# Kernel tuning notes

Hardware: AMD Instinct MI355X
Metric: run time of the kernel (lower is better)

## Reference

```python
import jax, jax.numpy as jnp
from jax import lax

D_MODEL = 1024
BATCH = 8
SEQ = 2048
DEPTH = 2

HEAD_DIM = 64
DSA_HEADS = 4
DSA_TOPK = 256
IDX_HEADS = 8
IDX_DIM = 32
FOX_HEADS = 6
NSA_HEADS = 6
NSA_KV_GROUPS = 2
NSA_HPG = NSA_HEADS // NSA_KV_GROUPS
NSA_CMP_LEN = 32
NSA_CMP_STRIDE = 16
NSA_SEL_BLOCK = 64
NSA_SEL_N = 16
NSA_WINDOW = 512
NSA_Q_BLOCK = 64

Q_BLOCK = 128
ROPE_THETA = 10000.0
LN_EPS = 1e-5
ALPHA = (2.0 * DEPTH) ** 0.25
BETA = (8.0 * DEPTH) ** -0.25

DSA_W = DSA_HEADS * HEAD_DIM
FOX_W = FOX_HEADS * HEAD_DIM
NSA_W = NSA_HEADS * HEAD_DIM
NSA_KV_W = NSA_KV_GROUPS * HEAD_DIM
MIX_W = DSA_W + FOX_W + NSA_W

IN_SPLITS = (
    ("dsa_q", DSA_W), ("dsa_k", HEAD_DIM), ("dsa_v", HEAD_DIM),
    ("idx_q", IDX_HEADS * IDX_DIM), ("idx_k", IDX_DIM), ("idx_w", IDX_HEADS),
    ("fox_q", FOX_W), ("fox_k", FOX_W), ("fox_v", FOX_W), ("fox_f", FOX_HEADS),
    ("nsa_q", NSA_W),
    ("nsa_kc", NSA_KV_W), ("nsa_vc", NSA_KV_W),
    ("nsa_ks", NSA_KV_W), ("nsa_vs", NSA_KV_W),
    ("nsa_kw", NSA_KV_W), ("nsa_vw", NSA_KV_W),
    ("nsa_g", 3 * NSA_HEADS),
    ("gate", MIX_W),
)
IN_WIDTH = sum(w for _, w in IN_SPLITS)


def split_cols(h):
    out, off = {}, 0
    for name, w in IN_SPLITS:
        out[name] = h[..., off:off + w]
        off += w
    return out


def layer_norm(x, g, b):
    xf = x.astype(jnp.float32)
    mu = jnp.mean(xf, -1, keepdims=True)
    var = jnp.mean(jnp.square(xf - mu), -1, keepdims=True)
    return ((xf - mu) * lax.rsqrt(var + LN_EPS) * g + b).astype(x.dtype)


def rope(x, pos):
    half = x.shape[-1] // 2
    inv = ROPE_THETA ** (-jnp.arange(half, dtype=jnp.float32) / half)
    ang = pos.astype(jnp.float32)[:, None] * inv[None, :]
    cos = jnp.cos(ang)[:, None, :]
    sin = jnp.sin(ang)[:, None, :]
    x1, x2 = x[..., :half], x[..., half:]
    return jnp.concatenate([x1 * cos - x2 * sin, x1 * sin + x2 * cos], -1).astype(x.dtype)


def masked_softmax(s, mask):
    s = jnp.where(mask, s.astype(jnp.float32), -jnp.inf)
    m = jnp.max(s, -1, keepdims=True)
    m = jnp.where(jnp.isfinite(m), m, 0.0)
    e = jnp.where(mask, jnp.exp(s - m), 0.0)
    return e / jnp.maximum(jnp.sum(e, -1, keepdims=True), 1e-30)


def stack_blocks(out):
    nb, B, T, H, D = out.shape
    return out.transpose(1, 0, 2, 3, 4).reshape(B, nb * T, H, D)


def dsa_mixer(q, k, v, iq, ik, iw):
    B, S, H, D = q.shape
    topk = min(DSA_TOPK, S // 4)
    kpos = jnp.arange(S)
    scale = D ** -0.5
    gather = jax.vmap(lambda kb, ib: kb[ib])

    def block(i):
        t0 = i * Q_BLOCK
        tpos = t0 + jnp.arange(Q_BLOCK)
        qb = lax.dynamic_slice_in_dim(q, t0, Q_BLOCK, 1)
        iqb = lax.dynamic_slice_in_dim(iq, t0, Q_BLOCK, 1)
        iwb = lax.dynamic_slice_in_dim(iw, t0, Q_BLOCK, 1).astype(jnp.float32)
        isc = jnp.einsum("bthd,bsd->bths", iqb, ik).astype(jnp.float32)
        isc = jnp.einsum("bth,bths->bts", iwb, jax.nn.relu(isc))
        causal = kpos[None, :] <= tpos[:, None]
        isc = jnp.where(causal[None], isc, -jnp.inf)
        _, idx = lax.top_k(isc, topk)
        kg = gather(k, idx)
        vg = gather(v, idx)
        valid = idx <= tpos[None, :, None]
        s = jnp.einsum("bthd,btkd->bthk", qb, kg) * scale
        p = masked_softmax(s, valid[:, :, None, :])
        return jnp.einsum("bthk,btkd->bthd", p.astype(v.dtype), vg)

    return stack_blocks(lax.map(block, jnp.arange(S // Q_BLOCK)))


def fox_mixer(q, k, v, logf):
    B, S, H, D = q.shape
    cum = jnp.cumsum(logf.astype(jnp.float32), axis=1).transpose(0, 2, 1)
    kpos = jnp.arange(S)
    scale = D ** -0.5

    def block(i):
        t0 = i * Q_BLOCK
        tpos = t0 + jnp.arange(Q_BLOCK)
        qb = lax.dynamic_slice_in_dim(q, t0, Q_BLOCK, 1)
        cb = lax.dynamic_slice_in_dim(cum, t0, Q_BLOCK, 2)
        s = jnp.einsum("bthd,bshd->bhts", qb, k).astype(jnp.float32) * scale
        s = s + cb[:, :, :, None] - cum[:, :, None, :]
        causal = kpos[None, :] <= tpos[:, None]
        p = masked_softmax(s, causal)
        return jnp.einsum("bhts,bshd->bthd", p.astype(v.dtype), v)

    return stack_blocks(lax.map(block, jnp.arange(S // Q_BLOCK)))


def nsa_compress(kv, pe, w1, w2):
    B, S, G, D = kv.shape
    n_c = (S - NSA_CMP_LEN) // NSA_CMP_STRIDE + 1
    idx = jnp.arange(n_c)[:, None] * NSA_CMP_STRIDE + jnp.arange(NSA_CMP_LEN)[None, :]
    blocks = kv[:, idx] + pe[None, None, :, None, :]
    blocks = blocks.transpose(0, 1, 3, 2, 4).reshape(B, n_c, G, NSA_CMP_LEN * D)
    return jax.nn.silu(blocks @ w1) @ w2


def nsa_mixer(q, q_rot, kc, vc, ks, vs, kw, vw, gates):
    B, S, G, J, D = q.shape
    n_c = kc.shape[1]
    nsb = S // NSA_SEL_BLOCK
    n_sel = min(NSA_SEL_N, nsb)
    scale = D ** -0.5
    cstart = jnp.arange(n_c) * NSA_CMP_STRIDE
    cend = cstart + NSA_CMP_LEN - 1
    bstart = jnp.arange(nsb) * NSA_SEL_BLOCK
    overlap = ((cstart[:, None] < bstart[None, :] + NSA_SEL_BLOCK)
               & (cstart[:, None] + NSA_CMP_LEN > bstart[None, :])).astype(jnp.float32)
    ks_t = ks.transpose(0, 2, 1, 3)
    vs_t = vs.transpose(0, 2, 1, 3)
    pad = ((0, 0), (NSA_WINDOW, 0), (0, 0), (0, 0))
    kw_pad = jnp.pad(kw, pad)
    vw_pad = jnp.pad(vw, pad)
    gather = jax.vmap(jax.vmap(lambda kk, ii: kk[ii]))
    jb = jnp.arange(nsb)
    tok_off = jnp.arange(NSA_SEL_BLOCK)

    def block(i):
        T = NSA_Q_BLOCK
        t0 = i * T
        tpos = t0 + jnp.arange(T)
        qb = lax.dynamic_slice_in_dim(q, t0, T, 1)
        qrb = lax.dynamic_slice_in_dim(q_rot, t0, T, 1)
        gb = lax.dynamic_slice_in_dim(gates, t0, T, 1)
        s = jnp.einsum("btgjd,bcgd->bgjtc", qb, kc) * scale
        p_cmp = masked_softmax(s, cend[None, :] <= tpos[:, None])
        o_cmp = jnp.einsum("bgjtc,bcgd->btgjd", p_cmp.astype(vc.dtype), vc)
        score = jnp.einsum("bgjtc,cn->bgtn", p_cmp, overlap)
        cur = tpos // NSA_SEL_BLOCK
        forced = (jb[None, :] == 0) | (jb[None, :] == cur[:, None]) | (jb[None, :] == cur[:, None] - 1)
        future = bstart[None, :] > tpos[:, None]
        score = jnp.where(forced, jnp.inf, jnp.where(future, -jnp.inf, score))
        _, blk = lax.top_k(score, n_sel)
        tok = (blk[..., None] * NSA_SEL_BLOCK + tok_off).reshape(B, G, T, n_sel * NSA_SEL_BLOCK)
        kg = gather(ks_t, tok)
        vg = gather(vs_t, tok)
        s = jnp.einsum("btgjd,bgtnd->bgjtn", qrb, kg) * scale
        p = masked_softmax(s, (tok <= tpos[None, None, :, None])[:, :, None])
        o_slc = jnp.einsum("bgjtn,bgtnd->btgjd", p.astype(vs.dtype), vg)
        kwb = lax.dynamic_slice_in_dim(kw_pad, t0, NSA_WINDOW + T, 1)
        vwb = lax.dynamic_slice_in_dim(vw_pad, t0, NSA_WINDOW + T, 1)
        kpos = t0 - NSA_WINDOW + jnp.arange(NSA_WINDOW + T)
        wmask = ((kpos[None, :] <= tpos[:, None]) & (kpos[None, :] > tpos[:, None] - NSA_WINDOW)
                 & (kpos[None, :] >= 0))
        s = jnp.einsum("btgjd,bkgd->bgjtk", qrb, kwb) * scale
        p = masked_softmax(s, wmask)
        o_win = jnp.einsum("bgjtk,bkgd->btgjd", p.astype(vw.dtype), vwb)
        o = (gb[:, :, 0, :, :, None] * o_cmp + gb[:, :, 1, :, :, None] * o_slc
             + gb[:, :, 2, :, :, None] * o_win)
        return o.reshape(B, T, G * J, D)

    return stack_blocks(lax.map(block, jnp.arange(S // NSA_Q_BLOCK)))


def hybrid_layer(x, c, w_ada, b_ada, w_in, b_f, cmp_pe, cmp_w1, cmp_w2, w_out, ln_g, ln_b):
    B, S, _ = x.shape
    pos = jnp.arange(S)
    shift, scale, gate = jnp.split(c @ w_ada + b_ada, 3, axis=-1)
    u = x * (1.0 + scale[:, None, :]) + shift[:, None, :]
    h = split_cols(u @ w_in)

    dq = rope(h["dsa_q"].reshape(B, S, DSA_HEADS, HEAD_DIM), pos)
    dk = rope(h["dsa_k"][:, :, None, :], pos)[:, :, 0]
    iq = rope(h["idx_q"].reshape(B, S, IDX_HEADS, IDX_DIM), pos)
    ik = rope(h["idx_k"][:, :, None, :], pos)[:, :, 0]
    iw = h["idx_w"] * (IDX_HEADS ** -0.5)
    o_dsa = dsa_mixer(dq, dk, h["dsa_v"], iq, ik, iw)

    fq = h["fox_q"].reshape(B, S, FOX_HEADS, HEAD_DIM)
    fk = h["fox_k"].reshape(B, S, FOX_HEADS, HEAD_DIM)
    fv = h["fox_v"].reshape(B, S, FOX_HEADS, HEAD_DIM)
    logf = jax.nn.log_sigmoid(h["fox_f"].astype(jnp.float32) + b_f)
    o_fox = fox_mixer(fq, fk, fv, logf)

    kvs = lambda name: h[name].reshape(B, S, NSA_KV_GROUPS, HEAD_DIM)
    nq = h["nsa_q"].reshape(B, S, NSA_HEADS, HEAD_DIM)
    nq_rot = rope(nq, pos)
    kc = nsa_compress(kvs("nsa_kc"), cmp_pe[0], cmp_w1[0], cmp_w2[0])
    vc = nsa_compress(kvs("nsa_vc"), cmp_pe[1], cmp_w1[1], cmp_w2[1])
    ks = rope(kvs("nsa_ks"), pos)
    kw = rope(kvs("nsa_kw"), pos)
    gates = jax.nn.sigmoid(h["nsa_g"].reshape(B, S, 3, NSA_KV_GROUPS, NSA_HPG))
    grp = lambda t: t.reshape(B, S, NSA_KV_GROUPS, NSA_HPG, HEAD_DIM)
    o_nsa = nsa_mixer(grp(nq), grp(nq_rot), kc, vc, ks, kvs("nsa_vs"), kw, kvs("nsa_vw"), gates)

    mix = jnp.concatenate([o_dsa.reshape(B, S, DSA_W), o_fox.reshape(B, S, FOX_W),
                           o_nsa.reshape(B, S, NSA_W)], axis=-1)
    y = (mix * jax.nn.silu(h["gate"])) @ w_out
    return layer_norm(ALPHA * x + (1.0 + gate[:, None, :]) * y, ln_g, ln_b)


def setup_inputs(seed: int = 0) -> dict:
    key = jax.random.key(seed)
    ks = jax.random.split(key, 12)
    D = D_MODEL
    L = NSA_CMP_LEN
    nrm = lambda k, shape, s: jax.random.normal(k, shape, jnp.float32) * s
    return {
        "x": nrm(ks[0], (BATCH, SEQ, D), 1.0),
        "c": nrm(ks[1], (BATCH, D), 1.0),
        "w_ada": nrm(ks[2], (DEPTH, D, 3 * D), 0.1 * D ** -0.5),
        "b_ada": nrm(ks[3], (DEPTH, 3 * D), 0.01),
        "w_in": nrm(ks[4], (DEPTH, D, IN_WIDTH), D ** -0.5),
        "b_f": jax.random.uniform(ks[5], (DEPTH, FOX_HEADS), jnp.float32, 1.0, 4.0),
        "cmp_pe": nrm(ks[6], (DEPTH, 2, L, HEAD_DIM), 0.1),
        "cmp_w1": nrm(ks[7], (DEPTH, 2, L * HEAD_DIM, HEAD_DIM), (L * HEAD_DIM) ** -0.5),
        "cmp_w2": nrm(ks[8], (DEPTH, 2, HEAD_DIM, HEAD_DIM), HEAD_DIM ** -0.5),
        "w_out": nrm(ks[9], (DEPTH, MIX_W, D), BETA * MIX_W ** -0.5),
        "ln_g": 1.0 + nrm(ks[10], (DEPTH, D), 0.01),
        "ln_b": nrm(ks[11], (DEPTH, D), 0.01),
    }


def reference(x, c, w_ada, b_ada, w_in, b_f, cmp_pe, cmp_w1, cmp_w2, w_out, ln_g, ln_b):
    for l in range(DEPTH):
        x = hybrid_layer(x, c, w_ada[l], b_ada[l], w_in[l], b_f[l], cmp_pe[l], cmp_w1[l],
                         cmp_w2[l], w_out[l], ln_g[l], ln_b[l])
    return x
```

## Files before the change

### kernel.hip

```cpp
#include <hip/hip_runtime.h>
#include <hip/hip_cooperative_groups.h>
#include <stdint.h>
#include <stdio.h>
namespace cg = cooperative_groups;

#define DEV __device__ __forceinline__
typedef unsigned short bf16_t;
typedef short bf16x8 __attribute__((ext_vector_type(8)));
typedef short s16x4 __attribute__((ext_vector_type(4)));
typedef float f32x16 __attribute__((ext_vector_type(16)));
typedef float f32x4 __attribute__((ext_vector_type(4)));
typedef float f32x2 __attribute__((ext_vector_type(2)));
typedef unsigned u32x4 __attribute__((ext_vector_type(4)));
typedef unsigned u32x2 __attribute__((ext_vector_type(2)));
typedef short v4i16_t __attribute__((ext_vector_type(4)));
#define LDSAS __attribute__((address_space(3)))

constexpr int NB = 8, S = 2048, DM = 1024, NTOK = NB * S;
constexpr int HP = 4160, UP = 1088, WP = 1088, ZP = 1088, W1P = 2112;
constexpr int C_DSAQ = 0, C_DSAK = 256, C_DSAV = 320, C_IDXQ = 384, C_IDXK = 640, C_MISC = 672, C_FOXQ = 704, C_FOXK = 1088, C_FOXV = 1472,
              C_NSAQ = 1856, C_KC = 2240, C_VC = 2368, C_KS = 2496, C_VS = 2624, C_KW = 2752, C_VW = 2880, C_GATE = 3008;
constexpr float LOG2E = 1.4426950408889634f;
constexpr float QS = 0.125f * LOG2E;
constexpr float ALPHA = 1.4142135623730951f;
constexpr float NEG_INF = -__builtin_huge_valf();

constexpr size_t WS_CTRL = 0;
constexpr size_t WS_MOD = 16384;
constexpr size_t WS_CS64 = WS_MOD + 2 * 8 * 3072 * 4;
constexpr size_t WS_CS32 = WS_CS64 + 2048 * 32 * 8;
constexpr size_t WS_WINT = WS_CS32 + 2048 * 16 * 8;
constexpr size_t WS_WOUTT = WS_WINT + (size_t)2 * 4096 * WP * 2;
constexpr size_t WS_W1T = WS_WOUTT + (size_t)2 * 1024 * WP * 2;
constexpr size_t WS_U = WS_W1T + (size_t)2 * 2 * 64 * W1P * 2;
constexpr size_t WS_MIX = WS_U + (size_t)NTOK * UP * 2;
constexpr size_t WS_QROT = WS_MIX + (size_t)NTOK * UP * 2;
constexpr size_t WS_IW = WS_QROT + (size_t)NTOK * 384 * 2;
constexpr size_t WS_GSIG = WS_IW + (size_t)NTOK * 8 * 4;
constexpr size_t WS_LOGF = WS_GSIG + (size_t)NTOK * 20 * 4;
constexpr size_t WS_KC = WS_LOGF + (size_t)8 * 6 * 2048 * 4;
constexpr size_t WS_VC = WS_KC + (size_t)8 * 2 * 128 * 64 * 2;
constexpr size_t WS_H = WS_VC + (size_t)8 * 2 * 128 * 64 * 2;
constexpr size_t WS_BM = WS_H + (size_t)NTOK * HP * 2;
constexpr size_t WS_END = WS_BM + (size_t)NTOK * 64 * 4;
static_assert(WS_END <= (size_t)256 * 1024 * 1024, "workspace");

constexpr int SMEM_BYTES = 78848;

struct Params {
    const float *x, *c, *w_ada, *b_ada, *w_in, *b_f, *cmp_pe, *cmp_w1, *cmp_w2, *w_out, *ln_g, *ln_b;
    float* out; char* ws;
};

#define OPAQUE_V(x) asm volatile("" : "+v"(x))
#define CR(r) (((r) & 3) + 8 * ((r) >> 2))
DEV int crow(int r, int h) { return (r & 3) + 8 * (r >> 2) + 4 * h; }
typedef __bf16 bf16x2_t __attribute__((ext_vector_type(2)));
DEV unsigned cvt_pk(float lo, float hi) { const f32x2 v = {lo, hi}; return __builtin_bit_cast(unsigned, __builtin_convertvector(v, bf16x2_t)); }
DEV float bf_lo(unsigned v) { return __uint_as_float(v << 16); }
DEV float bf_hi(unsigned v) { return __uint_as_float(v & 0xffff0000u); }
DEV f32x16 mfma(bf16x8 a, bf16x8 b, f32x16 c) { return __builtin_amdgcn_mfma_f32_32x32x16_bf16(a, b, c, 0, 0, 0); }
DEV float fexp2(float x) { return __builtin_amdgcn_exp2f(x); }
DEV s16x4 vtr(const char* p) { return __builtin_bit_cast(s16x4, __builtin_amdgcn_ds_read_tr16_b64_v4i16((LDSAS v4i16_t*)p)); }
DEV bf16x8 cat4(s16x4 a, s16x4 b) { bf16x8 r; r[0] = a[0]; r[1] = a[1]; r[2] = a[2]; r[3] = a[3]; r[4] = b[0]; r[5] = b[1]; r[6] = b[2]; r[7] = b[3]; return r; }
DEV u32x4 pack8(const float* v) { u32x4 r; r.x = cvt_pk(v[0], v[1]); r.y = cvt_pk(v[2], v[3]); r.z = cvt_pk(v[4], v[5]); r.w = cvt_pk(v[6], v[7]); return r; }
DEV float sigmoidf_(float v) { return 1.0f / (1.0f + __expf(-v)); }

DEV void sincos_acc(float a, float& sn, float& cs) {
    const float q = rintf(a * 0.6366197723675814f);
    float y = fmaf(-q, 1.5703125f, a); y = fmaf(-q, 4.837512969970703125e-4f, y); y = fmaf(-q, 7.54978995489188216e-8f, y);
    const float z = y * y;
    const float sp = y + y * z * (-1.6666654611e-1f + z * (8.3321608736e-3f + z * (-1.9515295891e-4f)));
    const float cp = 1.0f + z * (-0.5f + z * (4.166664568298827e-2f + z * (-1.388731625493765e-3f + z * 2.443315711809948e-5f)));
    const int qi = ((int)q) & 3;
    sn = (qi == 0) ? sp : (qi == 1) ? cp : (qi == 2) ? -sp : -cp;
    cs = (qi == 0) ? cp : (qi == 1) ? -sp : (qi == 2) ? -cp : sp;
}

DEV int win_srccol(int n) {
    if (n < 672) return n;
    if (n < 704) { const int j = n - 672; return j < 8 ? 672 + j : (j < 14 ? 1832 + (j - 8) : 2990 + (j - 14)); }
    if (n < 1856) return 680 + (n - 704);
    if (n < 3008) return 1838 + (n - 1856);
    if (n < 4032) return n;
    return -1;
}
DEV void transpose_unit(const float* __restrict__ src, int ldsrc, bf16_t* __restrict__ dst, int ldd, int n0, int k0, bool winmap, char* smem) {
    float* t = (float*)smem;
    int tid_ = threadIdx.x; OPAQUE_V(tid_); const int tid = tid_;
    {
        const int nn = tid & 63, n = n0 + nn; const int sc = winmap ? win_srccol(n) : n;
#pragma unroll
        for (int i = 0; i < 16; ++i) { const int kk = (tid >> 6) + 4 * i; t[kk * 65 + nn] = sc >= 0 ? src[(size_t)(k0 + kk) * ldsrc + sc] : 0.f; }
    }
    __syncthreads();
    {
        const int nn = tid >> 2, kq = tid & 3; float v[16];
#pragma unroll
        for (int j = 0; j < 16; ++j) v[j] = t[(kq * 16 + j) * 65 + nn];
        u32x4* d = (u32x4*)(dst + (size_t)(n0 + nn) * ldd + k0 + kq * 16);
        d[0] = pack8(v); d[1] = pack8(v + 8);
    }
    __syncthreads();
}
DEV void mod_unit(const Params& p, int L, int cgi, char* smem) {
    float* cs = (float*)smem;
    float* red = (float*)(smem + 32768);
    int tid_ = threadIdx.x; OPAQUE_V(tid_); const int tid = tid_;
#pragma unroll
    for (int i = 0; i < 32; ++i) cs[tid + 256 * i] = p.c[tid + 256 * i];
    __syncthreads();
    const int cc = tid & 31, kk = tid >> 5, col = cgi * 32 + cc;
    float acc[8];
#pragma unroll
    for (int b = 0; b < 8; ++b) acc[b] = 0.f;
    const float* w = p.w_ada + ((size_t)L * 1024 + kk * 128) * 3072 + col;
#pragma unroll 8
    for (int k = 0; k < 128; ++k) {
        const float wv = w[(size_t)k * 3072];
#pragma unroll
        for (int b = 0; b < 8; ++b) acc[b] = fmaf(cs[b * 1024 + kk * 128 + k], wv, acc[b]);
    }
#pragma unroll
    for (int b = 0; b < 8; ++b) red[(kk * 8 + b) * 32 + cc] = acc[b];
    __syncthreads();
    {
        const int b = tid >> 5; float s = p.b_ada[L * 3072 + col];
#pragma unroll
        for (int k2 = 0; k2 < 8; ++k2) s += red[(k2 * 8 + b) * 32 + cc];
        ((float*)(p.ws + WS_MOD))[(L * 8 + b) * 3072 + col] = s;
    }
    __syncthreads();
}
DEV void phase_prep(const Params& p, char* smem) {
    constexpr int N_MOD = 192, N_TAB = 384, N_WIN = 2048, N_WOUT = 512, N_W1 = 128;
    constexpr int TOT = N_MOD + N_TAB + N_WIN + N_WOUT + N_W1;
    for (int u = blockIdx.x; u < TOT; u += gridDim.x) {
        int v = u;
        if (v < N_MOD) { mod_unit(p, v / 96, v % 96, smem); continue; }
        v -= N_MOD;
        if (v < N_TAB) {
            int tx_ = threadIdx.x; OPAQUE_V(tx_); const int idx = v * 256 + tx_;
            if (idx < 65536) {
                const int pos = idx >> 5, i = idx & 31; const float inv = powf(10000.0f, -(float)i / 32.0f);
                float sn, cs; sincos_acc((float)pos * inv, sn, cs);
                ((f32x2*)(p.ws + WS_CS64))[idx] = (f32x2){cs, sn};
            } else {
                const int id2 = idx - 65536; const int pos = id2 >> 4, i = id2 & 15; const float inv = powf(10000.0f, -(float)i / 16.0f);
                float sn, cs; sincos_acc((float)pos * inv, sn, cs);
                ((f32x2*)(p.ws + WS_CS32))[id2] = (f32x2){cs, sn};
            }
            continue;
        }
        v -= N_TAB;
        if (v < N_WIN) { const int L = v >> 10, r = v & 1023, nt = r >> 4, kt = r & 15;
            transpose_unit(p.w_in + (size_t)L * 1024 * 4032, 4032, (bf16_t*)(p.ws + WS_WINT) + (size_t)L * 4096 * WP, WP, nt * 64, kt * 64, true, smem); continue; }
        v -= N_WIN;
        if (v < N_WOUT) { const int L = v >> 8, r = v & 255, nt = r >> 4, kt = r & 15;
            transpose_unit(p.w_out + (size_t)L * 1024 * 1024, 1024, (bf16_t*)(p.ws + WS_WOUTT) + (size_t)L * 1024 * WP, WP, nt * 64, kt * 64, false, smem); continue; }
        v -= N_WOUT;
        { const int lk = v >> 5, kt = v & 31;
            transpose_unit(p.cmp_w1 + (size_t)lk * 2048 * 64, 64, (bf16_t*)(p.ws + WS_W1T) + (size_t)lk * 64 * W1P, W1P, 0, kt * 64, false, smem); }
    }
}

DEV void phase_u1(const Params& p) {
    const float* mod = (const float*)(p.ws + WS_MOD);
    bf16_t* U = (bf16_t*)(p.ws + WS_U);
    for (int u = blockIdx.x; u < 2048; u += gridDim.x) {
        int tx_ = threadIdx.x; OPAQUE_V(tx_);
#pragma unroll
        for (int i = 0; i < 4; ++i) {
            const int e = tx_ + 256 * i, row = 8 * u + (e >> 7), c8 = (e & 127) * 8, b = row >> 11;
            const f32x4* xp = (const f32x4*)(p.x + (size_t)row * 1024 + c8);
            const f32x4* sh = (const f32x4*)(mod + (size_t)b * 3072 + c8);
            const f32x4* sc = (const f32x4*)(mod + (size_t)b * 3072 + 1024 + c8);
            float v[8];
#pragma unroll
            for (int q = 0; q < 2; ++q) { const f32x4 xv = xp[q], s1 = sc[q], s0 = sh[q];
#pragma unroll
                for (int k = 0; k < 4; ++k) v[4 * q + k] = fmaf(xv[k], 1.0f + s1[k], s0[k]); }
            *(u32x4*)(U + (size_t)row * UP + c8) = pack8(v);
        }
    }
}

constexpr int KP = 72, CTP = 132;
constexpr int GST = 24576;
DEV void gemm_kloop(const bf16_t* __restrict__ X, int ldx, const bf16_t* __restrict__ W, int ldw, int K, int m0, int n0, char* smem, f32x16 (&acc)[2][4], int tid) {
    const int lane = tid & 63, w = __builtin_amdgcn_readfirstlane(tid >> 6), wm = w >> 1, wn = w & 1, r32 = lane & 31, h = lane >> 5;
    const bf16_t* xg[4]; const bf16_t* wg[2];
#pragma unroll
    for (int i = 0; i < 4; ++i) { const int row = 16 * (4 * w + i) + (lane >> 2), kc = (lane & 3) ^ ((row >> 2) & 3); xg[i] = X + (size_t)(m0 + row) * ldx + kc * 8; }
#pragma unroll
    for (int i = 0; i < 2; ++i) { const int row = 16 * (2 * w + i) + (lane >> 2), kc = (lane & 3) ^ ((row >> 2) & 3); wg[i] = W + (size_t)(n0 + row) * ldw + kc * 8; }
#define GEMM_STAGE(kt, stb) do { \
        _Pragma("unroll") for (int i = 0; i < 4; ++i) __builtin_amdgcn_global_load_lds((const unsigned*)(xg[i] + (kt) * 32), (LDSAS unsigned*)(smem + (stb) + (4 * w + i) * 1024), 16, 0, 0); \
        _Pragma("unroll") for (int i = 0; i < 2; ++i) __builtin_amdgcn_global_load_lds((const unsigned*)(wg[i] + (kt) * 32), (LDSAS unsigned*)(smem + (stb) + 16384 + (2 * w + i) * 1024), 16, 0, 0); } while (0)
#pragma unroll
    for (int i = 0; i < 2; ++i)
#pragma unroll
        for (int j = 0; j < 4; ++j)
#pragma unroll
            for (int r = 0; r < 16; ++r) acc[i][j][r] = 0.f;
    const int nk = K / 32;
    int offA[2], offB[4];
#pragma unroll
    for (int i = 0; i < 2; ++i) { const int ra = wm * 64 + 32 * i + r32; offA[i] = 16384 + ra * 64 + ((h ^ ((ra >> 2) & 3)) << 4); }
#pragma unroll
    for (int j = 0; j < 4; ++j) { const int rb = wn * 128 + 32 * j + r32; offB[j] = rb * 64 + ((h ^ ((rb >> 2) & 3)) << 4); }
    GEMM_STAGE(0, 0); GEMM_STAGE(1, GST);
    int cur = 0, nxt = 2 * GST;
    for (int kt = 0; kt < nk; ++kt) {
        if (kt + 1 < nk) asm volatile("s_waitcnt vmcnt(6)" ::: "memory");
        else asm volatile("s_waitcnt vmcnt(0)" ::: "memory");
        __builtin_amdgcn_s_barrier();
        asm volatile("" ::: "memory");
        if (kt + 2 < nk) GEMM_STAGE(kt + 2, nxt);
        const char* st = smem + cur;
#pragma unroll
        for (int s2 = 0; s2 < 2; ++s2) {
            bf16x8 a[2], b[4];
#pragma unroll
            for (int i = 0; i < 2; ++i) a[i] = *(const bf16x8*)(st + (offA[i] ^ (s2 << 5)));
#pragma unroll
            for (int j = 0; j < 4; ++j) b[j] = *(const bf16x8*)(st + (offB[j] ^ (s2 << 5)));
#pragma unroll
            for (int i = 0; i < 2; ++i)
#pragma unroll
                for (int j = 0; j < 4; ++j) acc[i][j] = mfma(a[i], b[j], acc[i][j]);
        }
        nxt = cur; cur = cur == 2 * GST ? 0 : cur + GST;
    }
#undef GEMM_STAGE
    __syncthreads();
}

constexpr int CSP = 136;
DEV float silu_fast(float a) { return a * __builtin_amdgcn_rcpf(1.0f + fexp2(-LOG2E * a)); }
DEV void cs_store4(bf16_t* Cs, int row, int col, float a, float b, float c, float d) { u32x2 v; v.x = cvt_pk(a, b); v.y = cvt_pk(c, d); *(u32x2*)(Cs + row * CSP + col) = v; }
DEV void cs_flush(const bf16_t* Cs, bf16_t* dst, size_t ldd, int tid) {
#pragma unroll
    for (int it = 0; it < 16; ++it) { const int row = (tid >> 4) + 16 * it, ch = tid & 15;
        *(u32x4*)(dst + (size_t)row * ldd + ch * 8) = *(const u32x4*)(Cs + row * CSP + ch * 8); }
}
DEV void phase_gemm_in(const Params& p, int L, char* smem) {
    const bf16_t* U = (const bf16_t*)(p.ws + WS_U);
    const bf16_t* W = (const bf16_t*)(p.ws + WS_WINT) + (size_t)L * 4096 * WP;
    bf16_t* H = (bf16_t*)(p.ws + WS_H);
    bf16_t* Cs = (bf16_t*)smem;
    for (int u = blockIdx.x; u < 2048; u += gridDim.x) {
        int tid_ = threadIdx.x; OPAQUE_V(tid_); const int tid = tid_;
        const int lane = tid & 63, w = __builtin_amdgcn_readfirstlane(tid >> 6), wm = w >> 1, wn = w & 1, r32 = lane & 31, h = lane >> 5;
        const int mt = u >> 5, nt = u & 31, m0 = mt * 256, c64 = 2 * nt + wm;
        f32x16 acc[2][4];
        gemm_kloop(U, UP, W, WP, 1024, m0, nt * 128, smem, acc, tid);
        const bool is_rope64 = c64 <= 4 || (c64 >= 29 && c64 <= 34) || c64 == 39 || c64 == 40 || c64 == 43 || c64 == 44;
        const bool is_nsaq = c64 >= 29 && c64 <= 34;
#pragma unroll
        for (int j = 0; j < 4; ++j) {
            const int trow = 128 * wn + 32 * j + r32, token = m0 + trow, pos = token & 2047;
            f32x16& A0 = acc[0][j]; f32x16& A1 = acc[1][j];
            if (is_rope64) {
                if (is_nsaq) {
#pragma unroll
                    for (int r = 0; r < 16; ++r) { A0[r] *= QS; A1[r] *= QS; }
                } else {
                    const float sc = c64 <= 3 ? QS : 1.0f;
                    const f32x2* ct = (const f32x2*)(p.ws + WS_CS64) + pos * 32 + 4 * h;
#pragma unroll
                    for (int a = 0; a < 4; ++a) {
                        const f32x4 c01 = *(const f32x4*)(ct + 8 * a), c23 = *(const f32x4*)(ct + 8 * a + 2);
                        const float cs_[4] = {c01[0], c01[2], c23[0], c23[2]}, sn_[4] = {c01[1], c01[3], c23[1], c23[3]};
#pragma unroll
                        for (int k = 0; k < 4; ++k) { const float x1 = A0[4 * a + k], x2 = A1[4 * a + k];
                            A0[4 * a + k] = (x1 * cs_[k] - x2 * sn_[k]) * sc; A1[4 * a + k] = (x1 * sn_[k] + x2 * cs_[k]) * sc; }
                    }
                }
            } else if ((c64 >= 6 && c64 <= 10)) {
                const f32x2* ct = (const f32x2*)(p.ws + WS_CS32) + pos * 16 + 4 * h;
#pragma unroll
                for (int a = 0; a < 2; ++a) {
                    const f32x4 c01 = *(const f32x4*)(ct + 8 * a), c23 = *(const f32x4*)(ct + 8 * a + 2);
                    const float cs_[4] = {c01[0], c01[2], c23[0], c23[2]}, sn_[4] = {c01[1], c01[3], c23[1], c23[3]};
#pragma unroll
                    for (int k = 0; k < 4; ++k) {
                        { const float x1 = A0[4 * a + k], x2 = A0[4 * (a + 2) + k]; A0[4 * a + k] = x1 * cs_[k] - x2 * sn_[k]; A0[4 * (a + 2) + k] = x1 * sn_[k] + x2 * cs_[k]; }
                        if (c64 != 10) { const float x1 = A1[4 * a + k], x2 = A1[4 * (a + 2) + k]; A1[4 * a + k] = x1 * cs_[k] - x2 * sn_[k]; A1[4 * (a + 2) + k] = x1 * sn_[k] + x2 * cs_[k]; }
                    }
                }
                if (c64 == 10) {
                    const int b = token >> 11;
                    float* iw = (float*)(p.ws + WS_IW) + (size_t)token * 8 + 4 * h;
                    *(f32x4*)iw = (f32x4){A1[0], A1[1], A1[2], A1[3]} * 0.35355339059327373f;
                    float* lf = (float*)(p.ws + WS_LOGF) + (size_t)b * 6 * 2048 + pos; float* gs = (float*)(p.ws + WS_GSIG) + (size_t)token * 20;
#pragma unroll
                    for (int a = 1; a < 4; ++a)
#pragma unroll
                        for (int k = 0; k < 4; ++k) {
                            const int f = 8 * a + k;
                            const float v = A1[4 * a + k];
                            if (a == 1) {
                                if (h == 0 || k < 2) { const int e = 4 * h + k; const float x = v + p.b_f[L * 6 + e]; lf[(size_t)e * 2048] = fminf(x, 0.f) - log1pf(expf(-fabsf(x))); }
                                else gs[k - 2] = 1.0f / (1.0f + expf(-v));
                            } else gs[f + 4 * h - 14] = 1.0f / (1.0f + expf(-v));
                        }
                }
            } else {
                const bool isq = (c64 >= 11 && c64 <= 16), silu = c64 >= 47;
#pragma unroll
                for (int r = 0; r < 16; ++r) {
                    if (silu) { A0[r] = silu_fast(A0[r]); A1[r] = silu_fast(A1[r]); }
                    else if (isq) { A0[r] *= QS; A1[r] *= QS; }
                }
            }
#pragma unroll
            for (int a = 0; a < 4; ++a) {
                cs_store4(Cs, trow, 64 * wm + 8 * a + 4 * h, A0[4 * a], A0[4 * a + 1], A0[4 * a + 2], A0[4 * a + 3]);
                cs_store4(Cs, trow, 64 * wm + 32 + 8 * a + 4 * h, A1[4 * a], A1[4 * a + 1], A1[4 * a + 2], A1[4 * a + 3]);
            }
        }
        __syncthreads();
        cs_flush(Cs, H + (size_t)m0 * HP + nt * 128, HP, tid);
        if (nt >= 14 && nt <= 17) {
            __syncthreads();
            if (is_nsaq) {
#pragma unroll
                for (int j = 0; j < 4; ++j) { const int trow = 128 * wn + 32 * j + r32, pos = (m0 + trow) & 2047;
                    const f32x16& A0 = acc[0][j]; const f32x16& A1 = acc[1][j];
                    const f32x2* ct = (const f32x2*)(p.ws + WS_CS64) + pos * 32 + 4 * h;
#pragma unroll
                    for (int a = 0; a < 4; ++a) {
                        const f32x4 c01 = *(const f32x4*)(ct + 8 * a), c23 = *(const f32x4*)(ct + 8 * a + 2);
                        const float cs_[4] = {c01[0], c01[2], c23[0], c23[2]}, sn_[4] = {c01[1], c01[3], c23[1], c23[3]};
                        float o1[4], o2[4];
#pragma unroll
                        for (int k = 0; k < 4; ++k) { const float x1 = A0[4 * a + k], x2 = A1[4 * a + k]; o1[k] = x1 * cs_[k] - x2 * sn_[k]; o2[k] = x1 * sn_[k] + x2 * cs_[k]; }
                        cs_store4(Cs, trow, 64 * wm + 8 * a + 4 * h, o1[0], o1[1], o1[2], o1[3]);
                        cs_store4(Cs, trow, 64 * wm + 32 + 8 * a + 4 * h, o2[0], o2[1], o2[2], o2[3]);
                    } }
            }
            __syncthreads();
            bf16_t* QR = (bf16_t*)(p.ws + WS_QROT);
#pragma unroll
            for (int it = 0; it < 16; ++it) { const int row = (tid >> 4) + 16 * it, ch = tid & 15; const int cc = 2 * nt + (ch >> 3);
                if (cc >= 29 && cc <= 34) *(u32x4*)(QR + (size_t)(m0 + row) * 384 + (cc - 29) * 64 + (ch & 7) * 8) = *(const u32x4*)(Cs + row * CSP + ch * 8); }
        }
        __syncthreads();
    }
}
DEV void phase_out(const Params& p, int L, char* smem) {
    const bf16_t* A = (const bf16_t*)(p.ws + WS_MIX);
    const bf16_t* W = (const bf16_t*)(p.ws + WS_WOUTT) + (size_t)L * 1024 * WP;
    bf16_t* Z = (bf16_t*)(p.ws + WS_H);
    const float* mod = (const float*)(p.ws + WS_MOD) + (size_t)L * 8 * 3072;
    bf16_t* Cs = (bf16_t*)smem;
    for (int u = blockIdx.x; u < 512; u += gridDim.x) {
        int tid_ = threadIdx.x; OPAQUE_V(tid_); const int tid = tid_;
        const int lane = tid & 63, w = __builtin_amdgcn_readfirstlane(tid >> 6), wm = w >> 1, wn = w & 1, r32 = lane & 31, h = lane >> 5;
        const int mt = u >> 3, nt = u & 7, m0 = mt * 256, n0 = nt * 128, b = m0 >> 11;
        f32x16 acc[2][4];
        gemm_kloop(A, UP, W, WP, 1024, m0, n0, smem, acc, tid);
        f32x4 g1[2][4];
#pragma unroll
        for (int i = 0; i < 2; ++i)
#pragma unroll
            for (int a = 0; a < 4; ++a) g1[i][a] = *(const f32x4*)(mod + (size_t)b * 3072 + 2048 + n0 + 64 * wm + 32 * i + 8 * a + 4 * h) + 1.0f;
#pragma unroll
        for (int j = 0; j < 4; ++j) { const int trow = 128 * wn + 32 * j + r32;
#pragma unroll
            for (int i = 0; i < 2; ++i)
#pragma unroll
                for (int a = 0; a < 4; ++a) cs_store4(Cs, trow, 64 * wm + 32 * i + 8 * a + 4 * h, acc[i][j][4 * a] * g1[i][a][0], acc[i][j][4 * a + 1] * g1[i][a][1], acc[i][j][4 * a + 2] * g1[i][a][2], acc[i][j][4 * a + 3] * g1[i][a][3]);
        }
        __syncthreads();
        cs_flush(Cs, Z + (size_t)m0 * ZP + n0, ZP, tid);
        __syncthreads();
    }
}
DEV void phase_ln(const Params& p, int L) {
    const bf16_t* Z = (const bf16_t*)(p.ws + WS_H);
    const float* xin = L == 0 ? p.x : p.out;
    const float* mod = (const float*)(p.ws + WS_MOD) + (size_t)8 * 3072;
    bf16_t* U = (bf16_t*)(p.ws + WS_U);
    for (int u = blockIdx.x; u < 1024; u += gridDim.x) {
        int tx_ = threadIdx.x; OPAQUE_V(tx_);
        const int lane = tx_ & 63, w = __builtin_amdgcn_readfirstlane(tx_ >> 6);
        for (int rr = 0; rr < 4; ++rr) {
            const int row = u * 16 + w * 4 + rr, b = row >> 11;
            f32x4 v[4]; float s = 0.f;
#pragma unroll
            for (int i = 0; i < 4; ++i) { const f32x4 xv = *(const f32x4*)(xin + (size_t)row * 1024 + 256 * i + 4 * lane);
                const u32x2 zz = *(const u32x2*)(Z + (size_t)row * ZP + 256 * i + 4 * lane);
                v[i] = (f32x4){bf_lo(zz.x), bf_hi(zz.x), bf_lo(zz.y), bf_hi(zz.y)} + ALPHA * xv; s += (v[i][0] + v[i][1]) + (v[i][2] + v[i][3]); }
#pragma unroll
            for (int o = 32; o >= 1; o >>= 1) s += __shfl_xor(s, o);
            const float mean = s * (1.0f / 1024.0f); float q = 0.f;
#pragma unroll
            for (int i = 0; i < 4; ++i)
#pragma unroll
                for (int k = 0; k < 4; ++k) { const float d = v[i][k] - mean; q = fmaf(d, d, q); }
#pragma unroll
            for (int o = 32; o >= 1; o >>= 1) q += __shfl_xor(q, o);
            const float rstd = rsqrtf(q * (1.0f / 1024.0f) + 1e-5f);
#pragma unroll
            for (int i = 0; i < 4; ++i) {
                const int col = 256 * i + 4 * lane;
                const f32x4 g = *(const f32x4*)(p.ln_g + L * 1024 + col), bb = *(const f32x4*)(p.ln_b + L * 1024 + col);
                f32x4 o;
#pragma unroll
                for (int k = 0; k < 4; ++k) o[k] = (v[i][k] - mean) * rstd * g[k] + bb[k];
                *(f32x4*)(p.out + (size_t)row * 1024 + col) = o;
                if (L == 0) {
                    const f32x4 sh = *(const f32x4*)(mod + (size_t)b * 3072 + col), sc = *(const f32x4*)(mod + (size_t)b * 3072 + 1024 + col);
                    u32x2 pk; pk.x = cvt_pk(fmaf(o[0], 1.0f + sc[0], sh[0]), fmaf(o[1], 1.0f + sc[1], sh[1])); pk.y = cvt_pk(fmaf(o[2], 1.0f + sc[2], sh[2]), fmaf(o[3], 1.0f + sc[3], sh[3]));
                    *(u32x2*)(U + (size_t)row * UP + col) = pk;
                }
            }
        }
    }
}

constexpr int KT_BYTES = 64 * KP * 2, VT_BYTES = 8192;
struct KVRegs { u32x4 k[2], v[2]; };
DEV void kv_load(KVRegs& r, const bf16_t* __restrict__ kg, const bf16_t* __restrict__ vg, size_t pitch, int tid) {
#pragma unroll
    for (int i = 0; i < 2; ++i) { const int c = tid + 256 * i, row = c >> 3, ch = c & 7;
        r.k[i] = *(const u32x4*)(kg + (size_t)row * pitch + ch * 8); r.v[i] = *(const u32x4*)(vg + (size_t)row * pitch + ch * 8); }
}
DEV void kv_store(const KVRegs& r, char* ksm, char* vsm, int tid) {
#pragma unroll
    for (int i = 0; i < 2; ++i) { const int c = tid + 256 * i, row = c >> 3, ch = c & 7;
        *(u32x4*)(ksm + (row * KP + ch * 8) * 2) = r.k[i];
        *(u32x4*)(vsm + (ch >> 2) * 4096 + row * 64 + (ch & 3) * 16) = r.v[i]; }
}
DEV void load_qf(const bf16_t* q  , int h, bf16x8* qf) {
#pragma unroll
    for (int s = 0; s < 4; ++s) qf[s] = *(const bf16x8*)(q + 16 * s + 8 * h);
}
DEV void qk_tile(const char* ksm, const bf16x8* qf, int r32, int h, f32x16& s0, f32x16& s1) {
#pragma unroll
    for (int r = 0; r < 16; ++r) { s0[r] = 0.f; s1[r] = 0.f; }
#pragma unroll
    for (int s = 0; s < 4; ++s) {
        const bf16x8 a0 = *(const bf16x8*)(ksm + (r32 * KP + 16 * s + 8 * h) * 2);
        const bf16x8 a1 = *(const bf16x8*)(ksm + ((32 + r32) * KP + 16 * s + 8 * h) * 2);
        s0 = mfma(a0, qf[s], s0); s1 = mfma(a1, qf[s], s1);
    }
}
DEV void pv_tile(const char* vsm, int kofs, const f32x16& pt, int lane, f32x16& o0, f32x16& o1) {
    const int h = lane >> 5;
    const char* vb = vsm + ((lane >> 4) & 1) * 32 + (lane & 3) * 8 + (4 * h + ((lane & 15) >> 2) + kofs) * 64;
#pragma unroll
    for (int sp = 0; sp < 2; ++sp) {
        bf16x8 pb;
        { u32x4 t; t.x = cvt_pk(pt[8 * sp], pt[8 * sp + 1]); t.y = cvt_pk(pt[8 * sp + 2], pt[8 * sp + 3]); t.z = cvt_pk(pt[8 * sp + 4], pt[8 * sp + 5]); t.w = cvt_pk(pt[8 * sp + 6], pt[8 * sp + 7]); pb = __builtin_bit_cast(bf16x8, t); }
        const bf16x8 a0 = cat4(vtr(vb + (16 * sp) * 64), vtr(vb + (16 * sp + 8) * 64));
        const bf16x8 a1 = cat4(vtr(vb + 4096 + (16 * sp) * 64), vtr(vb + 4096 + (16 * sp + 8) * 64));
// ... 553 lines not shown
    bf16x8 qr[4]; load_qf((const bf16_t*)(p.ws + WS_QROT) + ((size_t)b * S + tq) * 384 + 64 * (3 * g + j), h, qr);
    {
        FlashSt st; flash_init(st);
        f32x16 negm; fill16(negm, 0.f);
        unsigned rem = bsel;
        KVRegs kvr; kv_load(kvr, H + C_KS + 64 * g, H + C_VS + 64 * g, HP, tid);
        const int wt0 = q0 + 32 * w;
        while (rem) {
            const int nb = __ffs(rem) - 1; rem &= rem - 1u;
            __syncthreads();
            kv_store(kvr, ksm, vsm, tid);
            __syncthreads();
            if (rem) { const int nx = __ffs(rem) - 1; kv_load(kvr, H + (size_t)nx * 64 * HP + C_KS + 64 * g, H + (size_t)nx * 64 * HP + C_VS + 64 * g, HP, tid); }
            if ((wsel >> nb) & 1u) {
                f32x16 s0, s1; qk_tile_c(ksm, qr, r32, h, negm, negm, s0, s1);
                int lim = ((sel >> nb) & 1u) ? tq - 64 * nb - 4 * h : -1; OPAQUE_V(lim);
#pragma unroll
                for (int r = 0; r < 16; ++r) { s0[r] = CR(r) <= lim ? s0[r] : NEG_INF; s1[r] = (CR(r) + 32) <= lim ? s1[r] : NEG_INF; }
                if (flash_lazy(s0, s1, st, vsm, lane)) fill16(negm, -st.mref);
            }
        }
        float l = st.l; l += __shfl_xor(l, 32);
        const float sc_ = l > 0.f ? g1 / l : 0.f;
#pragma unroll
        for (int r = 0; r < 16; ++r) { ot0[r] = fmaf(st.o0[r], sc_, ot0[r]); ot1[r] = fmaf(st.o1[r], sc_, ot1[r]); }
    }
    {
        FlashSt st; flash_init(st);
        f32x16 negm; fill16(negm, 0.f);
        const int kfirst = q0 >= 512 ? (q0 - 512) >> 6 : 0, klast = (q0 + 127) >> 6;
        const int wt0 = q0 + 32 * w;
        const int wfirst = wt0 >= 511 ? (wt0 - 511) >> 6 : 0, wlast = (wt0 + 31) >> 6;
        KVRegs kvr; kv_load(kvr, H + (size_t)kfirst * 64 * HP + C_KW + 64 * g, H + (size_t)kfirst * 64 * HP + C_VW + 64 * g, HP, tid);
        for (int kt = kfirst; kt <= klast; ++kt) {
            __syncthreads();
            kv_store(kvr, ksm, vsm, tid);
            __syncthreads();
            if (kt < klast) kv_load(kvr, H + (size_t)(kt + 1) * 64 * HP + C_KW + 64 * g, H + (size_t)(kt + 1) * 64 * HP + C_VW + 64 * g, HP, tid);
            if (kt >= wfirst && kt <= wlast) {
                f32x16 s0, s1; qk_tile_c(ksm, qr, r32, h, negm, negm, s0, s1);
                if (!(64 * kt + 63 <= wt0 && 64 * kt > wt0 + 31 - 512)) {
                    int lim = tq - 64 * kt - 4 * h; OPAQUE_V(lim);
#pragma unroll
                    for (int r = 0; r < 16; ++r) { s0[r] = (unsigned)(lim - CR(r)) < 512u ? s0[r] : NEG_INF; s1[r] = (unsigned)(lim - CR(r) - 32) < 512u ? s1[r] : NEG_INF; }
                }
                if (flash_lazy(s0, s1, st, vsm, lane)) fill16(negm, -st.mref);
            }
        }
        float l = st.l; l += __shfl_xor(l, 32);
        const float sc_ = l > 0.f ? g2 / l : 0.f;
#pragma unroll
        for (int r = 0; r < 16; ++r) { ot0[r] = fmaf(st.o0[r], sc_, ot0[r]); ot1[r] = fmaf(st.o1[r], sc_, ot1[r]); }
    }
    write_mix(p, (size_t)b * S + tq, 640 + 64 * (3 * g + j), ot0, ot1, h);
    __syncthreads();
}


#define XB_TMO      128
#define XB_XCNT(j)  (256  + 64 * (j))
#define XB_XSUB(j)  (1280 + 64 * (j))
#define XB_XGEN(j)  (2304 + 64 * (j))
#define XB_TOP      3328
#define XB_TOPGEN   3392
#define XCD_BAR_WORDS 3456
#define XB_SPIN_CAP (1u << 22)
DEV unsigned xb_ld(unsigned* p) { return __hip_atomic_load(p, __ATOMIC_RELAXED, __HIP_MEMORY_SCOPE_AGENT); }
DEV unsigned xb_add(unsigned* p, unsigned v) { return __hip_atomic_fetch_add(p, v, __ATOMIC_RELAXED, __HIP_MEMORY_SCOPE_AGENT); }
DEV unsigned xb_xcc_id() { return (unsigned)__builtin_amdgcn_s_getreg((3 << 11) | 20) & 0xFu; }
#define XB_SPIN(cond, bar) do { unsigned _sp = 0; while (cond) { __builtin_amdgcn_s_sleep(1); \
    if ((++_sp & 255u) == 0u) { if (xb_ld(&(bar)[XB_TMO])) break; if (_sp > XB_SPIN_CAP) { atomicAdd(&(bar)[XB_TMO], 1u); break; } } } } while (0)
struct XcdBarrier { unsigned* bar; unsigned x; volatile LDSAS unsigned* st; };
DEV XcdBarrier xcd_barrier_post(unsigned* bar, volatile LDSAS unsigned* st) {
    XcdBarrier b; b.bar = bar; b.x = xb_xcc_id(); b.st = st;
    if (threadIdx.x == 0) (void)xb_add(&bar[XB_XCNT(b.x)], 1u);
    return b;
}
DEV void xcd_barrier_complete(unsigned* bar, unsigned x, unsigned& nloc, unsigned& nx) {
    const unsigned G = gridDim.x * gridDim.y * gridDim.z;
    unsigned sum, cnt, mine, sp = 0u;
    for (;;) {
        sum = 0u; cnt = 0u; mine = 0u;
#pragma unroll
        for (unsigned j = 0; j < 16; ++j) { const unsigned c = xb_ld(&bar[XB_XCNT(j)]); sum += c; cnt += (c > 0u) ? 1u : 0u; mine = (j == x) ? c : mine; }
        if (sum == G) break;
        __builtin_amdgcn_s_sleep(1);
        if ((++sp & 255u) == 0u) { if (xb_ld(&bar[XB_TMO])) break; if (sp > XB_SPIN_CAP) { atomicAdd(&bar[XB_TMO], 1u); break; } }
    }
    nloc = mine > 0u ? mine : 1u; nx = cnt > 0u ? cnt : 1u;
}
DEV void xcd_barrier(const XcdBarrier& b) {
    asm volatile("s_waitcnt vmcnt(0)" ::: "memory");
    __syncthreads();
    if (threadIdx.x == 0) {
        unsigned* bar = b.bar;
        __builtin_amdgcn_s_waitcnt(0);
        unsigned nloc = b.st[0], nx = b.st[1];
        if (nloc == 0u) { xcd_barrier_complete(bar, b.x, nloc, nx); b.st[0] = nloc; b.st[1] = nx; }
        const unsigned old = xb_add(&bar[XB_XSUB(b.x)], 1u);
        const unsigned gen = old / nloc;
        if (old + 1u == (gen + 1u) * nloc) {
            __builtin_amdgcn_fence(__ATOMIC_RELEASE, "agent");
            asm volatile("s_waitcnt vmcnt(0)" ::: "memory");
            const unsigned og = xb_add(&bar[XB_TOP], 1u);
            const unsigned tg = og / nx;
            if (og + 1u == (tg + 1u) * nx) xb_add(&bar[XB_TOPGEN], 1u);
            else XB_SPIN(xb_ld(&bar[XB_TOPGEN]) == tg, bar);
            __builtin_amdgcn_fence(__ATOMIC_ACQUIRE, "agent");
            xb_add(&bar[XB_XGEN(b.x)], 1u);
            asm volatile("s_waitcnt vmcnt(0)" ::: "memory");
        } else {
            XB_SPIN(xb_ld(&bar[XB_XGEN(b.x)]) == gen, bar);
            __builtin_amdgcn_fence(__ATOMIC_ACQUIRE, "agent");
            asm volatile("s_waitcnt vmcnt(0)" ::: "memory");
        }
    }
    __syncthreads();
}
DEV int grab_unit(unsigned* ctr, char* smem) {
    volatile LDSAS unsigned* st = (volatile LDSAS unsigned*)(smem + SMEM_BYTES - 16);
    __syncthreads();
    if (threadIdx.x == 0) st[2] = __hip_atomic_fetch_add(ctr, 1u, __ATOMIC_RELAXED, __HIP_MEMORY_SCOPE_AGENT);
    __syncthreads();
    return (int)st[2];
}
DEV void phase_mid(const Params& p, int L, char* smem, unsigned* ctr, int tmask = 7) {
    constexpr int N_CMP = 128, N_FOX = 768, N_IDX = 2048;
    for (;;) {
        const int u = grab_unit(ctr, smem);
        if (u >= N_CMP + N_FOX + N_IDX) break;
        int v = u;
        if (v < N_CMP) { const int kv = v & 1, g = (v >> 1) & 1, cc = (v >> 2) & 3, b = v >> 4; if (tmask & 4) cmp_unit(p, L, kv, b, g, cc, smem); continue; }
        v -= N_CMP;
        if (v < N_FOX) { const int qb = 15 - v / 48, r = v % 48; if (tmask & 2) fox_unit(p, r / 6, r % 6, qb, smem); continue; }
        v -= N_FOX;
        { const int sb8 = 255 - (v >> 3), b = v & 7; if (tmask & 1) dsa_index_unit(p, b, sb8, smem); }
    }
}
DEV void phase_nsa(const Params& p, char* smem, unsigned* ctr) {
    for (;;) {
        const int u = grab_unit(ctr, smem);
        if (u >= 768 + 512) break;
        const int sI = 15 - u / 80, r = u % 80;
        if (r < 48) { const int b = r / 6, g = (r % 6) / 3, j = r % 3; nsa_unit(p, b, g, sI, j, smem); }
        else { const int r2 = r - 48, qb = 4 * sI + 3 - (r2 >> 3), b = r2 & 7; dsa_attn_unit(p, b, qb, smem); }
    }
}
#ifndef PHASE_MASK
#define PHASE_MASK 0xffff
#endif
DEV void run_phase(const Params& p, int ph, char* smem, int rep = 0) {
    unsigned* ctr = (unsigned*)(p.ws + WS_CTRL) + 3584 + 16 * (ph + 12 * rep);
    if (ph == 0) { if (PHASE_MASK & 1) phase_prep(p, smem); return; }
    if (ph == 1) { if (PHASE_MASK & 2) phase_u1(p); return; }
    const int L = (ph - 2) / 5, k = (ph - 2) % 5;
    if (k == 0) { if (PHASE_MASK & 4) phase_gemm_in(p, L, smem); }
    else if (k == 1) { if (PHASE_MASK & 8) phase_mid(p, L, smem, ctr); }
    else if (k == 2) { if (PHASE_MASK & 16) phase_nsa(p, smem, ctr); }
    else if (k == 3) { if (PHASE_MASK & 32) phase_out(p, L, smem); }
    else { if (PHASE_MASK & 64) phase_ln(p, L); }
}
constexpr int N_PHASES = 12;

#ifndef REPEAT_KIND
#define REPEAT_KIND -1
#endif
DEV int phase_kind(int ph) { return ph < 2 ? ph : 2 + (ph - 2) % 5; }
template <bool COOP>
__global__ void __launch_bounds__(256, 2) mega(Params p, int ph_lo, int ph_hi) {
    extern __shared__ __attribute__((aligned(16))) char smem[];
    volatile LDSAS unsigned* st = (volatile LDSAS unsigned*)(smem + SMEM_BYTES - 16);
    XcdBarrier xb;
    if (COOP) {
        if (threadIdx.x == 0) { st[0] = 0u; st[1] = 0u; }
        __syncthreads();
        xb = xcd_barrier_post((unsigned*)(p.ws + WS_CTRL), st);
    }
    for (int ph = ph_lo; ph < ph_hi; ++ph) {
        run_phase(p, ph, smem);
        if (COOP) {
            if (REPEAT_KIND >= 0 && REPEAT_KIND < 7 && phase_kind(ph) == REPEAT_KIND) { xcd_barrier(xb); run_phase(p, ph, smem, 1); }
            if (REPEAT_KIND >= 7 && REPEAT_KIND <= 9 && phase_kind(ph) == 3) { xcd_barrier(xb); phase_mid(p, (ph - 2) / 5, smem, (unsigned*)(p.ws + WS_CTRL) + 3584 + 16 * (ph + 12), 1 << (REPEAT_KIND - 7)); }
            if (ph + 1 < ph_hi) xcd_barrier(xb);
        }
    }
}

#ifndef N_LAUNCH_MODE
#define N_LAUNCH_MODE 1
#endif

extern "C" void kernel_launch(void* const* d_in, const int* in_sizes, int n_in, void* d_out, int out_size, void* d_ws, size_t ws_size, hipStream_t stream) {
    static int grid = 0;
    if (grid == 0) {
        int dev = 0, cus = 0, per_cu = 0;
        hipGetDevice(&dev);
        hipDeviceGetAttribute(&cus, hipDeviceAttributeMultiprocessorCount, dev);
        hipFuncSetAttribute((const void*)mega<true>, hipFuncAttributeMaxDynamicSharedMemorySize, SMEM_BYTES);
        hipFuncSetAttribute((const void*)mega<false>, hipFuncAttributeMaxDynamicSharedMemorySize, SMEM_BYTES);
        hipOccupancyMaxActiveBlocksPerMultiprocessor(&per_cu, (const void*)mega<true>, 256, SMEM_BYTES);
        if (per_cu < 1) per_cu = 1;
        if (per_cu > 2) per_cu = 2;
        grid = cus * per_cu;
        if (ws_size < WS_END) { fprintf(stderr, "workspace too small: %zu < %zu\n", ws_size, (size_t)WS_END); grid = -1; }
    }
    if (grid < 0) return;
    Params p{};
    p.x = (const float*)d_in[0]; p.c = (const float*)d_in[1]; p.w_ada = (const float*)d_in[2]; p.b_ada = (const float*)d_in[3];
    p.w_in = (const float*)d_in[4]; p.b_f = (const float*)d_in[5]; p.cmp_pe = (const float*)d_in[6]; p.cmp_w1 = (const float*)d_in[7];
    p.cmp_w2 = (const float*)d_in[8]; p.w_out = (const float*)d_in[9]; p.ln_g = (const float*)d_in[10]; p.ln_b = (const float*)d_in[11];
    p.out = (float*)d_out; p.ws = (char*)d_ws;
    (void)hipMemsetAsync((char*)d_ws + WS_CTRL, 0, 16384, stream);
#if N_LAUNCH_MODE == 1
    hipLaunchKernelGGL(mega<true>, dim3(grid), dim3(256), SMEM_BYTES, stream, p, 0, N_PHASES);
#else
    for (int ph = 0; ph < N_PHASES; ++ph) hipLaunchKernelGGL(mega<false>, dim3(grid), dim3(256), SMEM_BYTES, stream, p, ph, ph + 1);
#endif
}
```

Baseline: 1.396 ms.

## Defer weight transposes into the u1 phase, interleave GEMM prefetch, use fast transcendentals

The prep phase now transposes only the layer-0 input weight. The layer-1 w_in, w_out and cmp_w1 transposes are moved into the u1 phase, so they spread across blocks alongside the modulation pass and the critical path before the first GEMM is shorter. The GEMM k-loop loads both LDS sub-fragments up front and splits the next-stage global_load_lds calls between the two MFMA groups, using sched_barriers to force the overlap. It also staggers the n-tile order per grid pass to spread load on the weight columns, and replaces the expf/log1pf sigmoid and logsigmoid with hardware exp2/log/rcp, which trades a little precision for speed.

```diff
diff --git a/kernel.hip b/kernel.hip
--- a/kernel.hip
+++ b/kernel.hip
@@ -133,8 +133,8 @@
     __syncthreads();
 }
 DEV void phase_prep(const Params& p, char* smem) {
-    constexpr int N_MOD = 192, N_TAB = 384, N_WIN = 2048, N_WOUT = 512, N_W1 = 128;
-    constexpr int TOT = N_MOD + N_TAB + N_WIN + N_WOUT + N_W1;
+    constexpr int N_MOD = 192, N_TAB = 384, N_WIN = 1024;
+    constexpr int TOT = N_MOD + N_TAB + N_WIN;
     for (int u = blockIdx.x; u < TOT; u += gridDim.x) {
         int v = u;
         if (v < N_MOD) { mod_unit(p, v / 96, v % 96, smem); continue; }
@@ -153,21 +153,26 @@
             continue;
         }
         v -= N_TAB;
-        if (v < N_WIN) { const int L = v >> 10, r = v & 1023, nt = r >> 4, kt = r & 15;
-            transpose_unit(p.w_in + (size_t)L * 1024 * 4032, 4032, (bf16_t*)(p.ws + WS_WINT) + (size_t)L * 4096 * WP, WP, nt * 64, kt * 64, true, smem); continue; }
-        v -= N_WIN;
-        if (v < N_WOUT) { const int L = v >> 8, r = v & 255, nt = r >> 4, kt = r & 15;
-            transpose_unit(p.w_out + (size_t)L * 1024 * 1024, 1024, (bf16_t*)(p.ws + WS_WOUTT) + (size_t)L * 1024 * WP, WP, nt * 64, kt * 64, false, smem); continue; }
-        v -= N_WOUT;
-        { const int lk = v >> 5, kt = v & 31;
-            transpose_unit(p.cmp_w1 + (size_t)lk * 2048 * 64, 64, (bf16_t*)(p.ws + WS_W1T) + (size_t)lk * 64 * W1P, W1P, 0, kt * 64, false, smem); }
-    }
-}
-
-DEV void phase_u1(const Params& p) {
+        { const int nt = v >> 4, kt = v & 15;
+            transpose_unit(p.w_in, 4032, (bf16_t*)(p.ws + WS_WINT), WP, nt * 64, kt * 64, true, smem); }
+    }
+}
+DEV void prep_late_unit(const Params& p, int v, char* smem) {
+    if (v < 1024) { const int nt = v >> 4, kt = v & 15;
+        transpose_unit(p.w_in + (size_t)1024 * 4032, 4032, (bf16_t*)(p.ws + WS_WINT) + (size_t)4096 * WP, WP, nt * 64, kt * 64, true, smem); return; }
+    v -= 1024;
+    if (v < 512) { const int L = v >> 8, r = v & 255, nt = r >> 4, kt = r & 15;
+        transpose_unit(p.w_out + (size_t)L * 1024 * 1024, 1024, (bf16_t*)(p.ws + WS_WOUTT) + (size_t)L * 1024 * WP, WP, nt * 64, kt * 64, false, smem); return; }
+    v -= 512;
+    { const int lk = v >> 5, kt = v & 31;
+        transpose_unit(p.cmp_w1 + (size_t)lk * 2048 * 64, 64, (bf16_t*)(p.ws + WS_W1T) + (size_t)lk * 64 * W1P, W1P, 0, kt * 64, false, smem); }
+}
+DEV void phase_u1(const Params& p, char* smem) {
     const float* mod = (const float*)(p.ws + WS_MOD);
     bf16_t* U = (bf16_t*)(p.ws + WS_U);
-    for (int u = blockIdx.x; u < 2048; u += gridDim.x) {
+    for (int u0 = blockIdx.x; u0 < 2048 + 1664; u0 += gridDim.x) {
+        if (u0 >= 2048) { prep_late_unit(p, u0 - 2048, smem); continue; }
+        const int u = u0;
         int tx_ = threadIdx.x; OPAQUE_V(tx_);
 #pragma unroll
         for (int i = 0; i < 4; ++i) {
@@ -216,20 +221,38 @@
         else asm volatile("s_waitcnt vmcnt(0)" ::: "memory");
         __builtin_amdgcn_s_barrier();
         asm volatile("" ::: "memory");
-        if (kt + 2 < nk) GEMM_STAGE(kt + 2, nxt);
         const char* st = smem + cur;
-#pragma unroll
-        for (int s2 = 0; s2 < 2; ++s2) {
-            bf16x8 a[2], b[4];
-#pragma unroll
-            for (int i = 0; i < 2; ++i) a[i] = *(const bf16x8*)(st + (offA[i] ^ (s2 << 5)));
-#pragma unroll
-            for (int j = 0; j < 4; ++j) b[j] = *(const bf16x8*)(st + (offB[j] ^ (s2 << 5)));
-#pragma unroll
-            for (int i = 0; i < 2; ++i)
-#pragma unroll
-                for (int j = 0; j < 4; ++j) acc[i][j] = mfma(a[i], b[j], acc[i][j]);
-        }
+        bf16x8 a0[2], b0[4], a1[2], b1[4];
+#pragma unroll
+        for (int i = 0; i < 2; ++i) a0[i] = *(const bf16x8*)(st + offA[i]);
+#pragma unroll
+        for (int j = 0; j < 4; ++j) b0[j] = *(const bf16x8*)(st + offB[j]);
+#pragma unroll
+        for (int i = 0; i < 2; ++i) a1[i] = *(const bf16x8*)(st + (offA[i] ^ 32));
+#pragma unroll
+        for (int j = 0; j < 4; ++j) b1[j] = *(const bf16x8*)(st + (offB[j] ^ 32));
+        __builtin_amdgcn_sched_barrier(0);
+        const bool more = kt + 2 < nk;
+        if (more) {
+#pragma unroll
+            for (int i = 0; i < 3; ++i) __builtin_amdgcn_global_load_lds((const unsigned*)(xg[i] + (kt + 2) * 32), (LDSAS unsigned*)(smem + nxt + (4 * w + i) * 1024), 16, 0, 0);
+        }
+        __builtin_amdgcn_sched_barrier(0);
+#pragma unroll
+        for (int i = 0; i < 2; ++i)
+#pragma unroll
+            for (int j = 0; j < 4; ++j) acc[i][j] = mfma(a0[i], b0[j], acc[i][j]);
+        __builtin_amdgcn_sched_barrier(0);
+        if (more) {
+            __builtin_amdgcn_global_load_lds((const unsigned*)(xg[3] + (kt + 2) * 32), (LDSAS unsigned*)(smem + nxt + (4 * w + 3) * 1024), 16, 0, 0);
+#pragma unroll
+            for (int i = 0; i < 2; ++i) __builtin_amdgcn_global_load_lds((const unsigned*)(wg[i] + (kt + 2) * 32), (LDSAS unsigned*)(smem + nxt + 16384 + (2 * w + i) * 1024), 16, 0, 0);
+        }
+        __builtin_amdgcn_sched_barrier(0);
+#pragma unroll
+        for (int i = 0; i < 2; ++i)
+#pragma unroll
+            for (int j = 0; j < 4; ++j) acc[i][j] = mfma(a1[i], b1[j], acc[i][j]);
         nxt = cur; cur = cur == 2 * GST ? 0 : cur + GST;
     }
 #undef GEMM_STAGE
@@ -249,10 +272,11 @@
     const bf16_t* W = (const bf16_t*)(p.ws + WS_WINT) + (size_t)L * 4096 * WP;
     bf16_t* H = (bf16_t*)(p.ws + WS_H);
     bf16_t* Cs = (bf16_t*)smem;
+    const int VGRID_ = gridDim.x;
     for (int u = blockIdx.x; u < 2048; u += gridDim.x) {
         int tid_ = threadIdx.x; OPAQUE_V(tid_); const int tid = tid_;
         const int lane = tid & 63, w = __builtin_amdgcn_readfirstlane(tid >> 6), wm = w >> 1, wn = w & 1, r32 = lane & 31, h = lane >> 5;
-        const int mt = u >> 5, nt = u & 31, m0 = mt * 256, c64 = 2 * nt + wm;
+        const int mt = u >> 5, nt = ((u & 31) + 8 * (u / (int)VGRID_)) & 31, m0 = mt * 256, c64 = 2 * nt + wm;
         f32x16 acc[2][4];
         gemm_kloop(U, UP, W, WP, 1024, m0, nt * 128, smem, acc, tid);
         const bool is_rope64 = c64 <= 4 || (c64 >= 29 && c64 <= 34) || c64 == 39 || c64 == 40 || c64 == 43 || c64 == 44;
@@ -301,9 +325,9 @@
                             const int f = 8 * a + k;
                             const float v = A1[4 * a + k];
                             if (a == 1) {
-                                if (h == 0 || k < 2) { const int e = 4 * h + k; const float x = v + p.b_f[L * 6 + e]; lf[(size_t)e * 2048] = fminf(x, 0.f) - log1pf(expf(-fabsf(x))); }
-                                else gs[k - 2] = 1.0f / (1.0f + expf(-v));
-                            } else gs[f + 4 * h - 14] = 1.0f / (1.0f + expf(-v));
+                                if (h == 0 || k < 2) { const int e = 4 * h + k; const float x = v + p.b_f[L * 6 + e]; lf[(size_t)e * 2048] = fminf(x, 0.f) - 0.6931471805599453f * __builtin_amdgcn_logf(1.0f + fexp2(-LOG2E * fabsf(x))); }
+                                else gs[k - 2] = __builtin_amdgcn_rcpf(1.0f + fexp2(-LOG2E * v));
+                            } else gs[f + 4 * h - 14] = __builtin_amdgcn_rcpf(1.0f + fexp2(-LOG2E * v));
                         }
                 }
             } else {
@@ -1163,7 +1187,7 @@
 DEV void run_phase(const Params& p, int ph, char* smem, int rep = 0) {
     unsigned* ctr = (unsigned*)(p.ws + WS_CTRL) + 3584 + 16 * (ph + 12 * rep);
     if (ph == 0) { if (PHASE_MASK & 1) phase_prep(p, smem); return; }
-    if (ph == 1) { if (PHASE_MASK & 2) phase_u1(p); return; }
+    if (ph == 1) { if (PHASE_MASK & 2) phase_u1(p, smem); return; }
     const int L = (ph - 2) / 5, k = (ph - 2) % 5;
     if (k == 0) { if (PHASE_MASK & 4) phase_gemm_in(p, L, smem); }
     else if (k == 1) { if (PHASE_MASK & 8) phase_mid(p, L, smem, ctr); }
```

After: 1.337 ms. 4.2% less time.
